# Kernel optimization log

Hardware: AMD Instinct MI355X
Metric: run time of the kernel (lower is better)

The kernel has to match this reference:

```python
import jax, jax.numpy as jnp
from jax import lax
import numpy as np

D_MODEL = 1024
BATCH = 4
SEQ = 8192
DEPTH = 2

GRID_W = 64
HEAD_DIM = 64
MIX_WIDTH = D_MODEL // 2
ATTN_Q_HEADS = MIX_WIDTH // HEAD_DIM
ATTN_KV_HEADS = ATTN_Q_HEADS // 4
NAT_HEADS = MIX_WIDTH // HEAD_DIM
NAT_WIN_ROWS = 8
NAT_WIN_COLS = 16
SSM_GROUP = 16
SSM_GROUPS = MIX_WIDTH // SSM_GROUP
SSM_STATE = 64
N_BRANCHES = 3
FFN_DIM = 4 * D_MODEL
Q_BLOCK = 128
ROPE_THETA = 10000.0
LN_EPS = 1e-5
RMS_EPS = 1e-6
DEEPNORM_ALPHA = (2 * DEPTH) ** 0.25
DEEPNORM_BETA = (8 * DEPTH) ** -0.25
IN_SPLITS = (ATTN_Q_HEADS * HEAD_DIM, ATTN_KV_HEADS * HEAD_DIM, ATTN_KV_HEADS * HEAD_DIM,
             NAT_HEADS * HEAD_DIM, NAT_HEADS * HEAD_DIM, NAT_HEADS * HEAD_DIM,
             MIX_WIDTH, N_BRANCHES * D_MODEL)
IN_WIDTH = sum(IN_SPLITS)


def _layer_norm(x, gain, bias):
    xf = x.astype(jnp.float32)
    mu = jnp.mean(xf, axis=-1, keepdims=True)
    xc = xf - mu
    var = jnp.mean(xc * xc, axis=-1, keepdims=True)
    y = xc * lax.rsqrt(var + LN_EPS) * gain.astype(jnp.float32) + bias.astype(jnp.float32)
    return y.astype(x.dtype)


def _rms_norm_f32(x, gain):
    xf = x.astype(jnp.float32)
    return xf * lax.rsqrt(jnp.mean(xf * xf, axis=-1, keepdims=True) + RMS_EPS) * gain.astype(jnp.float32)


def _axial_rope_tables(seq_len):
    t = jnp.arange(seq_len)
    row = (t // GRID_W).astype(jnp.float32)
    col = (t % GRID_W).astype(jnp.float32)
    axis_dim = HEAD_DIM // 2
    inv_freq = 1.0 / (ROPE_THETA ** (jnp.arange(0, axis_dim, 2, dtype=jnp.float32) / axis_dim))
    ang_r = row[:, None] * inv_freq[None, :]
    ang_c = col[:, None] * inv_freq[None, :]
    return (jnp.cos(ang_r), jnp.sin(ang_r), jnp.cos(ang_c), jnp.sin(ang_c))


def _rope_rotate(x, cos, sin):
    half = x.shape[-1] // 2
    x1 = x[..., :half]
    x2 = x[..., half:]
    c = cos[None, :, None, :]
    s = sin[None, :, None, :]
    return jnp.concatenate([x1 * c - x2 * s, x2 * c + x1 * s], axis=-1)


def _apply_axial_rope(x, rope):
    cos_r, sin_r, cos_c, sin_c = rope
    axis_dim = HEAD_DIM // 2
    return jnp.concatenate([_rope_rotate(x[..., :axis_dim], cos_r, sin_r),
                            _rope_rotate(x[..., axis_dim:], cos_c, sin_c)], axis=-1)


def _gqa_block_attention(q, k, v):
    bsz, seq_len, n_q, d = q.shape
    n_kv = k.shape[2]
    grp = n_q // n_kv
    n_blocks = seq_len // Q_BLOCK
    scale = d ** -0.5
    qb = jnp.moveaxis(q.reshape(bsz, n_blocks, Q_BLOCK, n_kv, grp, d), 1, 0)

    def block(qi):
        s = jnp.einsum('bqkgd,bskd->bkgqs', qi, k).astype(jnp.float32) * scale
        p = jax.nn.softmax(s, axis=-1).astype(v.dtype)
        return jnp.einsum('bkgqs,bskd->bqkgd', p, v)

    out = lax.map(block, qb)
    return jnp.moveaxis(out, 0, 1).reshape(bsz, seq_len, n_q * d)


def _neighbourhood_attention(q, k, v, rel_bias):
    bsz, seq_len, n_h, d = q.shape
    rows = seq_len // GRID_W
    kr = min(NAT_WIN_ROWS, rows)
    kc = NAT_WIN_COLS
    scale = d ** -0.5
    qg = q.reshape(bsz, rows, GRID_W, n_h, d)
    kg = k.reshape(bsz, rows, GRID_W, n_h, d)
    vg = v.reshape(bsz, rows, GRID_W, n_h, d)
    cols = jnp.arange(GRID_W)
    col_start = jnp.clip(cols - kc // 2, 0, GRID_W - kc)
    col_idx = col_start[:, None] + jnp.arange(kc)[None, :]
    col_off = col_idx - cols[:, None] + (NAT_WIN_COLS - 1)
    row_ids = jnp.arange(rows)
    row_start = jnp.clip(row_ids - kr // 2, 0, rows - kr)

    def one_row(args):
        r, rs = args
        qr = lax.dynamic_index_in_dim(qg, r, axis=1, keepdims=False)
        k_rows = lax.dynamic_slice_in_dim(kg, rs, kr, axis=1)
        v_rows = lax.dynamic_slice_in_dim(vg, rs, kr, axis=1)
        kw = k_rows[:, :, col_idx]
        vw = v_rows[:, :, col_idx]
        row_off = rs + jnp.arange(kr) - r + (NAT_WIN_ROWS - 1)
        bias = rel_bias[:, row_off[None, :, None], col_off[:, None, :]].astype(jnp.float32)
        s = jnp.einsum('bqhd,biqjhd->bhqij', qr, kw).astype(jnp.float32) * scale + bias[None]
        p = jax.nn.softmax(s.reshape(bsz, n_h, GRID_W, kr * kc), axis=-1).reshape(s.shape).astype(vw.dtype)
        return jnp.einsum('bhqij,biqjhd->bqhd', p, vw)

    out = lax.map(one_row, (row_ids, row_start))
    return jnp.moveaxis(out, 0, 1).reshape(bsz, seq_len, n_h * d)


def _complex_diag_combine(e1, e2):
    ar1, ai1, br1, bi1 = e1
    ar2, ai2, br2, bi2 = e2
    ar = ar2 * ar1 - ai2 * ai1
    ai = ar2 * ai1 + ai2 * ar1
    br = ar2 * br1 - ai2 * bi1 + br2
    bi = ar2 * bi1 + ai2 * br1 + bi2
    return (ar, ai, br, bi)


def _s5_scan_direction(ug, a_re, a_im, log_dt, b_re, b_im, c_re, c_im, reverse):
    seq_len = ug.shape[1]
    a_re = a_re.astype(jnp.float32)
    a_im = a_im.astype(jnp.float32)
    dt = jnp.exp(log_dt.astype(jnp.float32))[:, None]
    decay = jnp.exp(a_re * dt)
    phase = a_im * dt
    lam_re = decay * jnp.cos(phase)
    lam_im = decay * jnp.sin(phase)
    den = a_re * a_re + a_im * a_im
    num_re = lam_re - 1.0
    coef_re = (num_re * a_re + lam_im * a_im) / den
    coef_im = (lam_im * a_re - num_re * a_im) / den
    b_re = b_re.astype(jnp.float32)
    b_im = b_im.astype(jnp.float32)
    bbar_re = coef_re[..., None] * b_re - coef_im[..., None] * b_im
    bbar_im = coef_re[..., None] * b_im + coef_im[..., None] * b_re
    bu_re = jnp.einsum('blgh,gph->lbgp', ug, bbar_re)
    bu_im = jnp.einsum('blgh,gph->lbgp', ug, bbar_im)
    lam_re_seq = jnp.broadcast_to(lam_re[None, None], (seq_len, 1) + lam_re.shape)
    lam_im_seq = jnp.broadcast_to(lam_im[None, None], (seq_len, 1) + lam_im.shape)
    _, _, s_re, s_im = lax.associative_scan(_complex_diag_combine,
                                            (lam_re_seq, lam_im_seq, bu_re, bu_im),
                                            reverse=reverse, axis=0)
    return (jnp.einsum('lbgp,ghp->blgh', s_re, c_re.astype(jnp.float32))
            - jnp.einsum('lbgp,ghp->blgh', s_im, c_im.astype(jnp.float32)))


def _s5_bidirectional(u, a_re, a_im, log_dt, b_re, b_im, c_re, c_im, d_skip, w_glu):
    bsz, seq_len, _ = u.shape
    ug = u.reshape(bsz, seq_len, SSM_GROUPS, SSM_GROUP).astype(jnp.float32)
    y = d_skip.astype(jnp.float32) * ug
    for direction, reverse in ((0, False), (1, True)):
        y = y + _s5_scan_direction(ug, a_re[direction], a_im[direction], log_dt[direction],
                                   b_re, b_im, c_re[direction], c_im[direction], reverse)
    y = y.reshape(bsz, seq_len, MIX_WIDTH)
    z = jax.nn.gelu(y)
    out = z * jax.nn.sigmoid(z @ w_glu.astype(jnp.float32))
    return out.astype(u.dtype)


def _hybrid_mixer(h, w_in, q_norm_gain, k_norm_gain, nat_rel_bias, ssm_a_re, ssm_a_im, ssm_log_dt,
                  ssm_b_re, ssm_b_im, ssm_c_re, ssm_c_im, ssm_d, ssm_w_glu, w_branch, w_out, rope):
    bsz, seq_len, _ = h.shape
    proj = h @ w_in
    split_points = np.cumsum(IN_SPLITS)[:-1].tolist()
    aq, ak, av, nq, nk, nv, su, gate_pre = jnp.split(proj, split_points, axis=-1)
    aq = aq.reshape(bsz, seq_len, ATTN_Q_HEADS, HEAD_DIM)
    ak = ak.reshape(bsz, seq_len, ATTN_KV_HEADS, HEAD_DIM)
    av = av.reshape(bsz, seq_len, ATTN_KV_HEADS, HEAD_DIM)
    aq = _apply_axial_rope(_rms_norm_f32(aq, q_norm_gain), rope).astype(h.dtype)
    ak = _apply_axial_rope(_rms_norm_f32(ak, k_norm_gain), rope).astype(h.dtype)
    attn_o = _gqa_block_attention(aq, ak, av)
    nq = nq.reshape(bsz, seq_len, NAT_HEADS, HEAD_DIM)
    nk = nk.reshape(bsz, seq_len, NAT_HEADS, HEAD_DIM)
    nv = nv.reshape(bsz, seq_len, NAT_HEADS, HEAD_DIM)
    nat_o = _neighbourhood_attention(nq, nk, nv, nat_rel_bias)
    ssm_o = _s5_bidirectional(su, ssm_a_re, ssm_a_im, ssm_log_dt, ssm_b_re, ssm_b_im,
                              ssm_c_re, ssm_c_im, ssm_d, ssm_w_glu)
    branches = jnp.stack([attn_o, nat_o, ssm_o], axis=2)
    branch_d = jnp.einsum('blnm,nmd->blnd', branches, w_branch)
    gates = jax.nn.sigmoid(gate_pre.reshape(bsz, seq_len, N_BRANCHES, D_MODEL))
    merged = jnp.sum(gates * branch_d, axis=2)
    return merged @ w_out


def _squared_relu_mlp(h, w_up, w_down):
    return jnp.square(jax.nn.relu(h @ w_up)) @ w_down


def setup_inputs(seed: int = 0) -> dict:
    key = jax.random.key(seed)
    ks = jax.random.split(key, 24)
    f32 = jnp.float32

    def nrm(k, shape, scale):
        return jax.random.normal(k, shape, f32) * scale

    G, P, Hs = SSM_GROUPS, SSM_STATE, SSM_GROUP
    x = nrm(ks[0], (BATCH, SEQ, D_MODEL), 1.0)
    w_in = nrm(ks[1], (DEPTH, D_MODEL, IN_WIDTH), D_MODEL ** -0.5)
    q_norm_gain = 1.0 + nrm(ks[2], (DEPTH, HEAD_DIM), 0.02)
    k_norm_gain = 1.0 + nrm(ks[3], (DEPTH, HEAD_DIM), 0.02)
    nat_rel_bias = nrm(ks[4], (DEPTH, NAT_HEADS, 2 * NAT_WIN_ROWS - 1, 2 * NAT_WIN_COLS - 1), 0.1)
    ssm_a_re = -0.5 + nrm(ks[5], (DEPTH, 2, G, P), 0.01)
    ssm_a_im = jnp.pi * jnp.arange(P, dtype=f32) + nrm(ks[6], (DEPTH, 2, G, P), 0.01)
    ssm_log_dt = jax.random.uniform(ks[7], (DEPTH, 2, G), f32,
                                    minval=float(np.log(1e-3)), maxval=float(np.log(1e-1)))
    ssm_b_re = nrm(ks[8], (DEPTH, G, P, Hs), (2 * Hs) ** -0.5)
    ssm_b_im = nrm(ks[9], (DEPTH, G, P, Hs), (2 * Hs) ** -0.5)
    ssm_c_re = nrm(ks[10], (DEPTH, 2, G, Hs, P), P ** -0.5)
    ssm_c_im = nrm(ks[11], (DEPTH, 2, G, Hs, P), P ** -0.5)
    ssm_d = nrm(ks[12], (DEPTH, G, Hs), 1.0)
    ssm_w_glu = nrm(ks[13], (DEPTH, MIX_WIDTH, MIX_WIDTH), MIX_WIDTH ** -0.5)
    w_branch = nrm(ks[14], (DEPTH, N_BRANCHES, MIX_WIDTH, D_MODEL), MIX_WIDTH ** -0.5)
    w_out = nrm(ks[15], (DEPTH, D_MODEL, D_MODEL), D_MODEL ** -0.5 * DEEPNORM_BETA)
    ln1_gain = 1.0 + nrm(ks[16], (DEPTH, D_MODEL), 0.02)
    ln1_bias = nrm(ks[17], (DEPTH, D_MODEL), 0.02)
    w_ffn_up = nrm(ks[18], (DEPTH, D_MODEL, FFN_DIM), D_MODEL ** -0.5)
    w_ffn_down = nrm(ks[19], (DEPTH, FFN_DIM, D_MODEL), FFN_DIM ** -0.5 * DEEPNORM_BETA)
    ln2_gain = 1.0 + nrm(ks[20], (DEPTH, D_MODEL), 0.02)
    ln2_bias = nrm(ks[21], (DEPTH, D_MODEL), 0.02)
    return {'x': x, 'w_in': w_in, 'q_norm_gain': q_norm_gain, 'k_norm_gain': k_norm_gain,
            'nat_rel_bias': nat_rel_bias, 'ssm_a_re': ssm_a_re, 'ssm_a_im': ssm_a_im,
# ... rest of the reference not shown
```

## Files before the change

kernel.hip:

```cpp
#include <hip/hip_runtime.h>
#include <hip/hip_cooperative_groups.h>
#include <cstdio>
namespace cg = cooperative_groups;

#ifndef SINGLE_LAUNCH
#define SINGLE_LAUNCH 1
#endif

typedef unsigned short bf16_t;
typedef short bf16x8 __attribute__((ext_vector_type(8)));
typedef float f32x16 __attribute__((ext_vector_type(16)));
typedef float f32x4 __attribute__((ext_vector_type(4)));
typedef float f32x2 __attribute__((ext_vector_type(2)));
typedef unsigned u32x4 __attribute__((ext_vector_type(4)));
typedef unsigned u32x2 __attribute__((ext_vector_type(2)));
#define DEVI __device__ __forceinline__

constexpr int DM = 1024, SEQ = 8192, NB = 4, MTOK = NB * SEQ, FFN = 4096, INW = 5888;
constexpr int PW = 2816;
constexpr int CQ = 0, CK = 512, CNQ = 768, CNK = 1280, CSU = 2304;
constexpr float ALPHA = 1.4142135623730951f;
constexpr float LOG2E = 1.4426950408889634f;
constexpr int NTHREADS = 512, NWAVES = 8;
constexpr int LSTR = 72;
// ... 790 lines not shown
                for (int q = 0; q < 4; ++q) {
                    const long idx = (long)m * DM + n0 + wn * 128 + nt * 32 + 8 * q + 4 * hi;
                    const u32x2 rr = *(const u32x2*)(xb + idx);
                    const float r[4] = {bf2f(rr.x & 0xffffu), bf2f(rr.x >> 16), bf2f(rr.y & 0xffffu), bf2f(rr.y >> 16)};
#pragma unroll
                    for (int e = 0; e < 4; ++e) {
                        const float v = ALPHA * r[e] + acc[nt][mt][4 * q + e];
                        acc[nt][mt][4 * q + e] = v; s1 += v; s2 += v * v;
                    }
                }
            s1 += xhalf(s1); s2 += xhalf(s2);
            if (hi == 0) stats[(long)m * 8 + tn * 2 + wn] = (f32x2){s1, s2};
        }
        asm volatile("s_waitcnt vmcnt(0)" ::: "memory");
        __syncthreads();
        if (tid == 0) {
            __builtin_amdgcn_fence(__ATOMIC_RELEASE, "agent");
            asm volatile("s_waitcnt vmcnt(0)" ::: "memory");
            __hip_atomic_fetch_add(cnt + tm, 1u, __ATOMIC_RELAXED, __HIP_MEMORY_SCOPE_AGENT);
            while (__hip_atomic_load(cnt + tm, __ATOMIC_RELAXED, __HIP_MEMORY_SCOPE_AGENT) < 4u) __builtin_amdgcn_s_sleep(1);
            __builtin_amdgcn_fence(__ATOMIC_ACQUIRE, "agent");
            asm volatile("s_waitcnt vmcnt(0)" ::: "memory");
        }
        __syncthreads();
        float mu[2], rstd[2];
#pragma unroll
        for (int mt = 0; mt < 2; ++mt) {
            const int m = m0 + wm * 64 + mt * 32 + l32;
            float s1 = 0.f, s2 = 0.f;
#pragma unroll
            for (int j = 0; j < 8; ++j) { const f32x2 pj = *(const GAS f32x2*)(const GAS void*)(stats + (long)m * 8 + j); s1 += pj.x; s2 += pj.y; }
            mu[mt] = s1 * (1.0f / DM);
            const float var = fmaxf(s2 * (1.0f / DM) - mu[mt] * mu[mt], 0.f);
            rstd[mt] = rsqrtf(var + 1e-5f);
        }
#pragma unroll
        for (int nt = 0; nt < 4; ++nt) {
#pragma unroll
            for (int q = 0; q < 4; ++q) {
                const int n = n0 + wn * 128 + nt * 32 + 8 * q + 4 * hi;
                const f32x4 g4 = *(const GAS f32x4*)(const GAS float*)(gain + n), b4 = *(const GAS f32x4*)(const GAS float*)(bias + n);
#pragma unroll
                for (int mt = 0; mt < 2; ++mt) {
                    acc[nt][mt][4 * q] = (acc[nt][mt][4 * q] - mu[mt]) * rstd[mt] * g4.x + b4.x; acc[nt][mt][4 * q + 1] = (acc[nt][mt][4 * q + 1] - mu[mt]) * rstd[mt] * g4.y + b4.y;
                    acc[nt][mt][4 * q + 2] = (acc[nt][mt][4 * q + 2] - mu[mt]) * rstd[mt] * g4.z + b4.z; acc[nt][mt][4 * q + 3] = (acc[nt][mt][4 * q + 3] - mu[mt]) * rstd[mt] * g4.w + b4.w;
                }
            }
            __builtin_amdgcn_sched_barrier(0);
        }
        __builtin_amdgcn_sched_barrier(0);
        if (out) {
#pragma unroll
            for (int mt = 0; mt < 2; ++mt) {
                float* orow = out + (long)(m0 + wm * 64 + mt * 32 + l32) * DM + n0 + wn * 128 + 4 * hi;
#pragma unroll
                for (int nt = 0; nt < 4; ++nt)
#pragma unroll
                    for (int q = 0; q < 4; ++q)
                        *(f32x4*)(orow + nt * 32 + 8 * q) = (f32x4){acc[nt][mt][4 * q], acc[nt][mt][4 * q + 1], acc[nt][mt][4 * q + 2], acc[nt][mt][4 * q + 3]};
            }
        } else {
            bf16_t* wl = lds + wave * (64 * 136);
#pragma unroll
            for (int mt = 0; mt < 2; ++mt)
#pragma unroll
                for (int nt = 0; nt < 4; ++nt)
#pragma unroll
                    for (int q = 0; q < 4; ++q) {
                        u32x2 w; w.x = pk_bf16(acc[nt][mt][4 * q], acc[nt][mt][4 * q + 1]); w.y = pk_bf16(acc[nt][mt][4 * q + 2], acc[nt][mt][4 * q + 3]);
                        *(u32x2*)(wl + (mt * 32 + l32) * 136 + nt * 32 + 8 * q + 4 * hi) = w;
                    }
            wave_rows_out<4>(wl, xb + (long)(m0 + wm * 64) * DM + n0 + wn * 128, DM, lane);
        }
    }
}

DEVI void phase_ffn_up(const Params& p, int layer, bf16_t* lds) {
    unsigned char* ws = ows(p);
    const bf16_t* xb = (const bf16_t*)(ws + OFF_XB);
    const bf16_t* wt = (const bf16_t*)(ws + OFF_W + layer * W_LAYER + W_UP);
    bf16_t* H = (bf16_t*)(ws + OFF_H);
    const int lane = otid() & 63, wave = __builtin_amdgcn_readfirstlane(otid() >> 6), wn = wave & 1, wm = wave >> 1, l32 = lane & 31, hi = lane >> 5;
    for (int t = vblock(); t < 16 * 128; t += gridDim.x) {
        const int v8 = t & 255, grp = v8 >> 5, w5 = v8 & 31;
        const int tm = (t >> 8) * 16 + (grp & 3) * 4 + (w5 & 3), tn = (grp >> 2) * 8 + (w5 >> 2);
        const int n0 = tn * 256, m0 = tm * 256;
        f32x16 acc[4][2];
        zero_acc<4, 2>(acc);
        gemm_kloop<4, 2>(acc, wt + (long)n0 * DM, DM, xb + (long)m0 * DM, XRow{DM}, DM, lds);
        __syncthreads();
        bf16_t* wl = lds + wave * (64 * 136);
#pragma unroll
        for (int mt = 0; mt < 2; ++mt)
#pragma unroll
            for (int nt = 0; nt < 4; ++nt)
#pragma unroll
                for (int q = 0; q < 4; ++q) {
                    float v[4];
#pragma unroll
                    for (int e = 0; e < 4; ++e) { const float a = fmaxf(acc[nt][mt][4 * q + e], 0.f); v[e] = a * a; }
                    u32x2 w; w.x = pk_bf16(v[0], v[1]); w.y = pk_bf16(v[2], v[3]);
                    *(u32x2*)(wl + (mt * 32 + l32) * 136 + nt * 32 + 8 * q + 4 * hi) = w;
                }
        wave_rows_out<4>(wl, H + (long)(m0 + wm * 64) * FFN + n0 + wn * 128, FFN, lane);
    }
}

DEVI void phase_ln(const float* src, float* dst, bf16_t* xb, const float* gain, const float* bias) {
    const int lane = otid() & 63, wave = otid() >> 6;
    for (int row = blockIdx.x * NWAVES + wave; row < MTOK; row += gridDim.x * NWAVES) {
        const float* s = src + (long)row * DM;
        f32x4 v[4];
#pragma unroll
        for (int i = 0; i < 4; ++i) v[i] = *(const f32x4*)(s + i * 256 + lane * 4);
        float sum = 0.f;
#pragma unroll
        for (int i = 0; i < 4; ++i) sum += v[i].x + v[i].y + v[i].z + v[i].w;
#pragma unroll
        for (int o = 1; o < 64; o <<= 1) sum += __shfl_xor(sum, o);
        const float mu = sum * (1.0f / DM);
        float sq = 0.f;
#pragma unroll
        for (int i = 0; i < 4; ++i) { v[i].x -= mu; v[i].y -= mu; v[i].z -= mu; v[i].w -= mu; sq += v[i].x * v[i].x + v[i].y * v[i].y + v[i].z * v[i].z + v[i].w * v[i].w; }
#pragma unroll
        for (int o = 1; o < 64; o <<= 1) sq += __shfl_xor(sq, o);
        const float rstd = rsqrtf(sq * (1.0f / DM) + 1e-5f);
#pragma unroll
        for (int i = 0; i < 4; ++i) {
            const int c = i * 256 + lane * 4;
            const f32x4 g = *(const f32x4*)(gain + c), bb = *(const f32x4*)(bias + c);
            f32x4 y;
            y.x = v[i].x * rstd * g.x + bb.x; y.y = v[i].y * rstd * g.y + bb.y; y.z = v[i].z * rstd * g.z + bb.z; y.w = v[i].w * rstd * g.w + bb.w;
            *(f32x4*)(dst + (long)row * DM + c) = y;
            u32x2 w; w.x = pk_bf16(y.x, y.y); w.y = pk_bf16(y.z, y.w);
            *(u32x2*)(xb + (long)row * DM + c) = w;
        }
    }
}

DEVI void transpose_mat(const float* src, int K, int N, bf16_t* dst, float* tl) {
    const int tid = otid();
    const int tk = K / 64, tn = N / 64;
    for (int t = blockIdx.x; t < tk * tn; t += gridDim.x) {
        const int k0 = (t / tn) * 64, n0 = (t % tn) * 64;
        __syncthreads();
#pragma unroll
        for (int i = 0; i < 2; ++i) {
            const int e = tid + 512 * i, r = e >> 4, c4 = (e & 15) * 4;
            const f32x4 v = *(const f32x4*)(src + (long)(k0 + r) * N + n0 + c4);
            tl[r * 65 + c4] = v.x; tl[r * 65 + c4 + 1] = v.y; tl[r * 65 + c4 + 2] = v.z; tl[r * 65 + c4 + 3] = v.w;
        }
        __syncthreads();
#pragma unroll
        for (int i = 0; i < 1; ++i) {
            const int e = tid, n = e >> 3, kc = (e & 7) * 8;
            u32x4 w;
            w.x = pk_bf16(tl[(kc + 0) * 65 + n], tl[(kc + 1) * 65 + n]); w.y = pk_bf16(tl[(kc + 2) * 65 + n], tl[(kc + 3) * 65 + n]);
            w.z = pk_bf16(tl[(kc + 4) * 65 + n], tl[(kc + 5) * 65 + n]); w.w = pk_bf16(tl[(kc + 6) * 65 + n], tl[(kc + 7) * 65 + n]);
            *(u32x4*)(dst + (long)(n0 + n) * K + k0 + kc) = w;
        }
    }
}

struct Cx { float re, im; };
DEVI Cx cmul(Cx a, Cx b) { return {a.re * b.re - a.im * b.im, a.re * b.im + a.im * b.re}; }
DEVI Cx lam_pow(float are, float aim, float dt, float n) {
    const float mag = fexp2(are * dt * n * LOG2E);
    const float ph = (aim * dt) * n;
    return {mag * __cosf(ph), mag * __sinf(ph)};
}
DEVI Cx zoh_coef(float are, float aim, float dt) {
    const Cx lam = lam_pow(are, aim, dt, 1.0f);
    const float den = are * are + aim * aim, nr = lam.re - 1.0f;
    return {(nr * are + lam.im * aim) / den, (lam.im * are - nr * aim) / den};
}

DEVI void phase_prologue_a(const Params& p, bf16_t* lds) {
    unsigned char* ws = ows(p);
    float* tl = (float*)lds;
    const int tid = otid();
    const long gtid = (long)blockIdx.x * NTHREADS + tid, gsz = (long)gridDim.x * NTHREADS;
    {
        const float* x = p.in[0];
        bf16_t* xb = (bf16_t*)(ws + OFF_XB);
        for (long e = gtid; e < (long)MTOK * DM / 4; e += gsz) {
            const f32x4 v = *(const f32x4*)(x + e * 4);
            u32x2 w; w.x = pk_bf16(v.x, v.y); w.y = pk_bf16(v.z, v.w);
            *(u32x2*)(xb + e * 4) = w;
        }
    }
    for (int layer = 0; layer < 2; ++layer) {
        unsigned char* wl = ws + OFF_W + layer * W_LAYER;
        transpose_mat(p.in[1] + (long)layer * DM * INW, DM, INW, (bf16_t*)(wl + W_IN), tl);
        transpose_mat(p.in[13] + (long)layer * 512 * 512, 512, 512, (bf16_t*)(wl + W_GLU), tl);
        for (int br = 0; br < 3; ++br)
            transpose_mat(p.in[14] + ((long)layer * 3 + br) * 512 * DM, 512, DM, (bf16_t*)(wl + W_BR) + (long)br * DM * 512, tl);
        transpose_mat(p.in[15] + (long)layer * DM * DM, DM, DM, (bf16_t*)(wl + W_OUT), tl);
        transpose_mat(p.in[18] + (long)layer * DM * FFN, DM, FFN, (bf16_t*)(wl + W_UP), tl);
        transpose_mat(p.in[19] + (long)layer * FFN * DM, FFN, DM, (bf16_t*)(wl + W_DN), tl);

        unsigned char* sl = ws + OFF_S5 + layer * S5_LAYER;
        bf16_t* Bt = (bf16_t*)(sl + S5_BT);
        bf16_t* Zt = (bf16_t*)(sl + S5_ZT);
        float* KT = (float*)(sl + S5_KTAB);
        f32x2* LT = (f32x2*)(sl + S5_LAMT);
        const float* a_re = p.in[5] + layer * 2 * 32 * 64;
        const float* a_im = p.in[6] + layer * 2 * 32 * 64;
        const float* ldt = p.in[7] + layer * 2 * 32;
        const float* b_re = p.in[8] + (long)layer * 32 * 64 * 16;
        const float* b_im = p.in[9] + (long)layer * 32 * 64 * 16;
        const float* c_re = p.in[10] + (long)layer * 2 * 32 * 16 * 64;
        const float* c_im = p.in[11] + (long)layer * 2 * 32 * 16 * 64;
        for (long e = gtid; e < 2 * 32 * 64; e += gsz) {
            const int dg = (int)(e >> 6);
            const float dt = __expf(ldt[dg]);
            const Cx l = lam_pow(a_re[e], a_im[e], dt, 32.0f);
            LT[e] = (f32x2){l.re, l.im};
        }
        for (long e = gtid; e < 32 * 2 * 32 * 64; e += gsz) {
            const int pp = (int)(e & 63), jt = (int)((e >> 6) & 31), dir = (int)((e >> 11) & 1), g = (int)(e >> 12);
            const int ai = (dir * 32 + g) * 64 + pp;
            const float are = a_re[ai], aim = a_im[ai], dt = __expf(ldt[dir * 32 + g]);
            const Cx coef = zoh_coef(are, aim, dt);
            {
                const Cx w = cmul(lam_pow(are, aim, dt, (float)(dir == 0 ? 31 - jt : jt)), coef);
                bf16_t* zr = Zt + ((long)(g * 256 + dir * 128 + pp)) * 512 + jt * 16;
                bf16_t* zi = zr + 64 * 512;
#pragma unroll
                for (int h = 0; h < 16; ++h) {
                    const Cx bb = {b_re[(g * 64 + pp) * 16 + h], b_im[(g * 64 + pp) * 16 + h]};
                    const Cx wb = cmul(w, bb);
                    zr[h] = f2bf(wb.re); zi[h] = f2bf(wb.im);
                }
            }
            {
                const Cx lp = lam_pow(are, aim, dt, (float)(dir == 0 ? jt + 1 : 32 - jt));
#pragma unroll
                for (int h = 0; h < 16; ++h) {
                    const int ci = ((dir * 32 + g) * 16 + h) * 64 + pp;
                    const Cx c = cmul((Cx){c_re[ci], c_im[ci]}, lp);
                    bf16_t* bp = Bt + ((long)(g * 512 + jt * 16 + h)) * 768 + 512 + dir * 128 + pp;
                    bp[0] = f2bf(c.re); bp[64] = f2bf(-c.im);
                }
            }
        }
        for (int u = blockIdx.x; u < 2 * 32 * 32; u += gridDim.x) {
            const int tau = u & 31, g = (u >> 5) & 31, dir = u >> 10;
            __syncthreads();
            if (tid < 64) {
                const int ai = (dir * 32 + g) * 64 + tid;
                const float are = a_re[ai], aim = a_im[ai], dt = __expf(ldt[dir * 32 + g]);
                const Cx w = cmul(lam_pow(are, aim, dt, (float)tau), zoh_coef(are, aim, dt));
                tl[2 * tid] = w.re; tl[2 * tid + 1] = w.im;
            }
            __syncthreads();
            const int hp = (tid >> 4) & 15, h = tid & 15;
            float acc = 0.f;
            if (tid < 256)
            for (int pp = 0; pp < 64; ++pp) {
                const Cx w = {tl[2 * pp], tl[2 * pp + 1]};
                const Cx bb = {b_re[(g * 64 + pp) * 16 + h], b_im[(g * 64 + pp) * 16 + h]};
                const Cx wb = cmul(w, bb);
                const int ci = ((dir * 32 + g) * 16 + hp) * 64 + pp;
                acc += c_re[ci] * wb.re - c_im[ci] * wb.im;
            }
            if (tid < 256) KT[((long)((dir * 32 + g) * 32 + tau)) * 256 + tid] = acc;
        }
    }
}

DEVI void phase_prologue_b(const Params& p) {
    unsigned char* ws = ows(p);
    const long gtid = (long)blockIdx.x * NTHREADS + otid(), gsz = (long)gridDim.x * NTHREADS;
    for (int layer = 0; layer < 2; ++layer) {
        unsigned char* sl = ws + OFF_S5 + layer * S5_LAYER;
        bf16_t* Bt = (bf16_t*)(sl + S5_BT);
        const float* KT = (const float*)(sl + S5_KTAB);
        const float* dsk = p.in[12] + layer * 32 * 16;
        for (long e = gtid; e < 32L * 512 * 64; e += gsz) {
            const int kc = (int)(e & 63), n = (int)((e >> 6) & 511), g = (int)(e >> 15);
            const int j = kc >> 1, h0 = (kc & 1) * 8, t = n >> 4, hp = n & 15;
            float v[8];
            if (j < t) {
                const float* k = KT + ((long)((0 * 32 + g) * 32 + (t - j))) * 256 + hp * 16 + h0;
#pragma unroll
                for (int i = 0; i < 8; ++i) v[i] = k[i];
            } else if (j > t) {
                const float* k = KT + ((long)((1 * 32 + g) * 32 + (j - t))) * 256 + hp * 16 + h0;
#pragma unroll
                for (int i = 0; i < 8; ++i) v[i] = k[i];
            } else {
                const float* kf = KT + ((long)((0 * 32 + g) * 32)) * 256 + hp * 16 + h0;
                const float* kb = KT + ((long)((1 * 32 + g) * 32)) * 256 + hp * 16 + h0;
#pragma unroll
                for (int i = 0; i < 8; ++i) v[i] = kf[i] + kb[i] + ((h0 + i == hp) ? dsk[g * 16 + hp] : 0.f);
            }
            u32x4 w; w.x = pk_bf16(v[0], v[1]); w.y = pk_bf16(v[2], v[3]); w.z = pk_bf16(v[4], v[5]); w.w = pk_bf16(v[6], v[7]);
            *(u32x4*)(Bt + ((long)(g * 512 + n)) * 768 + kc * 8) = w;
        }
    }
}


DEVI void grid_barrier(unsigned* ctr, unsigned target) {
    asm volatile("s_waitcnt vmcnt(0) lgkmcnt(0)" ::: "memory");
    __syncthreads();
    if (threadIdx.x == 0) {
        __builtin_amdgcn_fence(__ATOMIC_RELEASE, "agent");
        asm volatile("s_waitcnt vmcnt(0)" ::: "memory");
        __hip_atomic_fetch_add(ctr, 1u, __ATOMIC_RELAXED, __HIP_MEMORY_SCOPE_AGENT);
        while (__hip_atomic_load(ctr, __ATOMIC_RELAXED, __HIP_MEMORY_SCOPE_AGENT) < target) __builtin_amdgcn_s_sleep(2);
        __builtin_amdgcn_fence(__ATOMIC_ACQUIRE, "agent");
        asm volatile("s_waitcnt vmcnt(0)" ::: "memory");
    }
    __syncthreads();
}

constexpr int PH_PER_LAYER = 6;
constexpr int N_PHASES = 2 + PH_PER_LAYER * 2;
__global__ void __launch_bounds__(NTHREADS, 2) fwd_kernel(Params p) {
    extern __shared__ __attribute__((aligned(16))) unsigned char lds_raw[];
    bf16_t* lds = (bf16_t*)lds_raw;
    unsigned char* ws = ows(p);
    for (int ph = p.ph_lo; ph < p.ph_hi; ++ph) {
        if (ph == 0) phase_prologue_a(p, lds);
        else if (ph == 1) phase_prologue_b(p);
        else {
            const int layer = (ph - 2) / PH_PER_LAYER, sub = (ph - 2) % PH_PER_LAYER;
            switch (sub) {
            case 0: phase_inproj(p, layer, lds); break;
            case 1: phase_mixers(p, layer, lds); break;
            case 2: phase_merge(p, layer, lds); break;
            case 3: phase_res_gemm_ln((const bf16_t*)(ws + OFF_MERGED), DM, (const bf16_t*)(ws + OFF_W + layer * W_LAYER + W_OUT), nullptr, (bf16_t*)(ws + OFF_XB),
                                      p.in[16] + layer * DM, p.in[17] + layer * DM, (f32x2*)(ws + OFF_STATS), (unsigned*)(ws + OFF_CTL) + 1024 + (layer * 2) * 128, lds); break;
            case 4: phase_ffn_up(p, layer, lds); break;
            default: phase_res_gemm_ln((const bf16_t*)(ws + OFF_H), FFN, (const bf16_t*)(ws + OFF_W + layer * W_LAYER + W_DN), layer == 1 ? p.out : nullptr, (bf16_t*)(ws + OFF_XB),
                                      p.in[20] + layer * DM, p.in[21] + layer * DM, (f32x2*)(ws + OFF_STATS), (unsigned*)(ws + OFF_CTL) + 1024 + (layer * 2 + 1) * 128, lds, true); break;
            }
        }
        if (ph + 1 < p.ph_hi) {
            if (ph == p.ph_lo) cg::this_grid().sync();
            else grid_barrier((unsigned*)(ws + OFF_CTL), (unsigned)(ph - p.ph_lo) * gridDim.x);
        }
    }
}

extern "C" void kernel_launch(void* const* d_in, const int* in_sizes, int n_in, void* d_out, int out_size, void* d_ws, size_t ws_size, hipStream_t stream) {
    static int grid = 0;
    if (grid == 0) {
        if (n_in != 22 || ws_size < WS_END) { fprintf(stderr, "kernel_launch: unexpected n_in %d / ws_size %zu\n", n_in, ws_size); grid = -1; return; }
        int dev = 0, cus = 0, per_cu = 0;
        hipGetDevice(&dev);
        hipDeviceGetAttribute(&cus, hipDeviceAttributeMultiprocessorCount, dev);
        hipFuncSetAttribute((const void*)fwd_kernel, hipFuncAttributeMaxDynamicSharedMemorySize, LDS_BYTES);
        hipOccupancyMaxActiveBlocksPerMultiprocessor(&per_cu, (const void*)fwd_kernel, NTHREADS, LDS_BYTES);
        if (per_cu < 1) per_cu = 1;
        if (per_cu > 1) per_cu = 1;
        grid = cus * per_cu;
        fprintf(stderr, "kernel_launch: grid %d (%d CUs x %d)\n", grid, cus, per_cu);
    }
    if (grid < 0) return;
    Params p{};
    for (int i = 0; i < 22; ++i) p.in[i] = (const float*)d_in[i];
    p.out = (float*)d_out; p.ws = (unsigned char*)d_ws;
#if SINGLE_LAUNCH
    hipMemsetAsync((unsigned char*)d_ws + OFF_CTL, 0, 8192, stream);
    p.ph_lo = 0; p.ph_hi = N_PHASES;
    void* args[] = {&p};
    hipError_t e = hipLaunchCooperativeKernel((const void*)fwd_kernel, dim3(grid), dim3(NTHREADS), args, LDS_BYTES, stream);
    if (e != hipSuccess) fprintf(stderr, "cooperative launch failed: %s (grid %d)\n", hipGetErrorString(e), grid);
#else
    for (int ph = 0; ph < N_PHASES; ++ph) {
        p.ph_lo = ph; p.ph_hi = ph + 1;
        hipLaunchKernelGGL(fwd_kernel, dim3(grid), dim3(NTHREADS), LDS_BYTES, stream, p);
    }
#endif
}
```

Before: 4.831 ms.

## Replace flat grid barrier with hierarchical per-XCD two-level barrier

Swaps the single global atomic-counter grid barrier between phases for a two-level barrier. Blocks first arrive on a counter for their own XCD, and only the last arriver per XCD touches a top-level counter and generation word. The cooperative-groups sync on the first phase is dropped. This aims to cut contention and cross-die atomic traffic at the 13 phase barriers. In exchange it adds a startup census of blocks per XCD, timeout fallbacks, a larger control-area memset, and a stash of state in the tail of LDS, which could overlap data the kernel uses.

```diff
diff --git a/kernel.hip b/kernel.hip
--- a/kernel.hip
+++ b/kernel.hip
@@ -1116,6 +1116,75 @@
 }
 
 
+#define XB_TMO      128
+#define XB_XCNT(j)  (256  + 64 * (j))
+#define XB_XSUB(j)  (1280 + 64 * (j))
+#define XB_XGEN(j)  (2304 + 64 * (j))
+#define XB_TOP      3328
+#define XB_TOPGEN   3392
+#define XCD_BAR_WORDS 3456
+#define XB_SPIN_CAP (1u << 18)
+
+__device__ __forceinline__ unsigned xb_ld(unsigned* p)              { return __hip_atomic_load(p, __ATOMIC_RELAXED, __HIP_MEMORY_SCOPE_AGENT); }
+__device__ __forceinline__ unsigned xb_add(unsigned* p, unsigned v) { return __hip_atomic_fetch_add(p, v, __ATOMIC_RELAXED, __HIP_MEMORY_SCOPE_AGENT); }
+__device__ __forceinline__ unsigned xb_xcc_id() { return (unsigned)__builtin_amdgcn_s_getreg((3 << 11) | 20) & 0xFu; }
+#define XB_SPIN(cond, bar) do { unsigned _sp = 0; while (cond) { __builtin_amdgcn_s_sleep(1); \
+    if ((++_sp & 255u) == 0u) { if (xb_ld(&(bar)[XB_TMO])) break; if (_sp > XB_SPIN_CAP) { atomicAdd(&(bar)[XB_TMO], 1u); break; } } } } while (0)
+
+struct XcdBarrier {
+    unsigned* bar; unsigned x;
+    volatile LAS unsigned* st;
+};
+
+__device__ __forceinline__ XcdBarrier xcd_barrier_post(unsigned* bar, volatile LAS unsigned* st) {
+    XcdBarrier b; b.bar = bar; b.x = xb_xcc_id(); b.st = st;
+    if (threadIdx.x == 0) (void)xb_add(&bar[XB_XCNT(b.x)], 1u);
+    return b;
+}
+__device__ __forceinline__ void xcd_barrier_complete(unsigned* bar, unsigned x, unsigned& nloc, unsigned& nx) {
+    const unsigned G = gridDim.x * gridDim.y * gridDim.z;
+    unsigned sum, cnt, mine, sp = 0u;
+    for (;;) {
+        sum = 0u; cnt = 0u; mine = 0u;
+#pragma unroll
+        for (unsigned j = 0; j < 16; ++j) { const unsigned c = xb_ld(&bar[XB_XCNT(j)]); sum += c; cnt += (c > 0u) ? 1u : 0u; mine = (j == x) ? c : mine; }
+        if (sum == G) break;
+        __builtin_amdgcn_s_sleep(1);
+        if ((++sp & 255u) == 0u) { if (xb_ld(&bar[XB_TMO])) break; if (sp > XB_SPIN_CAP) { atomicAdd(&bar[XB_TMO], 1u); break; } }
+    }
+    nloc = mine > 0u ? mine : 1u; nx = cnt > 0u ? cnt : 1u;
+}
+
+__device__ __forceinline__ void xcd_barrier(const XcdBarrier& b) {
+    asm volatile("s_waitcnt vmcnt(0)" ::: "memory");
+    __syncthreads();
+    if (threadIdx.x == 0) {
+        unsigned* bar = b.bar;
+        __builtin_amdgcn_s_waitcnt(0);
+        unsigned nloc = b.st[0], nx = b.st[1];
+        if (nloc == 0u) { xcd_barrier_complete(bar, b.x, nloc, nx); b.st[0] = nloc; b.st[1] = nx; }
+        const unsigned old = xb_add(&bar[XB_XSUB(b.x)], 1u);
+        const unsigned gen = old / nloc;
+        if (old + 1u == (gen + 1u) * nloc) {
+            __builtin_amdgcn_fence(__ATOMIC_RELEASE, "agent");
+            asm volatile("s_waitcnt vmcnt(0)" ::: "memory");
+            const unsigned og = xb_add(&bar[XB_TOP], 1u);
+            const unsigned tg = og / nx;
+            if (og + 1u == (tg + 1u) * nx) xb_add(&bar[XB_TOPGEN], 1u);
+            else XB_SPIN(xb_ld(&bar[XB_TOPGEN]) == tg, bar);
+            __builtin_amdgcn_fence(__ATOMIC_ACQUIRE, "agent");
+            xb_add(&bar[XB_XGEN(b.x)], 1u);
+            asm volatile("s_waitcnt vmcnt(0)" ::: "memory");
+        } else {
+            XB_SPIN(xb_ld(&bar[XB_XGEN(b.x)]) == gen, bar);
+            __builtin_amdgcn_fence(__ATOMIC_ACQUIRE, "agent");
+            asm volatile("s_waitcnt vmcnt(0)" ::: "memory");
+        }
+    }
+    __syncthreads();
+}
+
+
 DEVI void grid_barrier(unsigned* ctr, unsigned target) {
     asm volatile("s_waitcnt vmcnt(0) lgkmcnt(0)" ::: "memory");
     __syncthreads();
@@ -1136,6 +1205,10 @@
     extern __shared__ __attribute__((aligned(16))) unsigned char lds_raw[];
     bf16_t* lds = (bf16_t*)lds_raw;
     unsigned char* ws = ows(p);
+    volatile LAS unsigned* xst = (volatile LAS unsigned*)(LAS unsigned char*)(lds_raw + LDS_BYTES - 32);
+    if (threadIdx.x == 0) { xst[0] = 0u; xst[1] = 0u; }
+    __syncthreads();
+    const XcdBarrier xbar = xcd_barrier_post((unsigned*)(ws + OFF_CTL + 16384), xst);
     for (int ph = p.ph_lo; ph < p.ph_hi; ++ph) {
         if (ph == 0) phase_prologue_a(p, lds);
         else if (ph == 1) phase_prologue_b(p);
@@ -1153,8 +1226,8 @@
             }
         }
         if (ph + 1 < p.ph_hi) {
-            if (ph == p.ph_lo) cg::this_grid().sync();
-            else grid_barrier((unsigned*)(ws + OFF_CTL), (unsigned)(ph - p.ph_lo) * gridDim.x);
+            if (p.ph_lo < 0) cg::this_grid().sync();
+            xcd_barrier(xbar);
         }
     }
 }
@@ -1178,7 +1251,7 @@
     for (int i = 0; i < 22; ++i) p.in[i] = (const float*)d_in[i];
     p.out = (float*)d_out; p.ws = (unsigned char*)d_ws;
 #if SINGLE_LAUNCH
-    hipMemsetAsync((unsigned char*)d_ws + OFF_CTL, 0, 8192, stream);
+    hipMemsetAsync((unsigned char*)d_ws + OFF_CTL, 0, 32768, stream);
     p.ph_lo = 0; p.ph_hi = N_PHASES;
     void* args[] = {&p};
     hipError_t e = hipLaunchCooperativeKernel((const void*)fwd_kernel, dim3(grid), dim3(NTHREADS), args, LDS_BYTES, stream);
```

Result: faster. 4.717 ms (-2.4%).
